# Kernel optimization log

Hardware: AMD Instinct MI355X
Metric: run time of the kernel (lower is better)

## Reference

```python
"""Two layers of a hybrid parallel-branch backbone for a flow-matching generator over latent tokens.

Inputs:
  x      (BATCH, SEQ, D_MODEL)    noisy latent tokens (flattened grid, row = t // GRID_W, col = t % GRID_W)
  c      (BATCH, D_MODEL)         per-sample conditioning vector (timestep + pooled condition)
  ctx    (BATCH, CTX_LEN, D_MODEL) context tokens, an un-noised prefix processed by the same layers
  c_ctx  (D_MODEL,)               learned constant conditioning vector for context tokens
  per-layer weights stacked over DEPTH.
Output:
  (BATCH, SEQ, D_MODEL) latent stream after DEPTH layers.

Each layer: sandwich RMSNorm with adaLN shift/scale/gate, one combined input projection feeding two
parallel token mixers (windowed GQA with sink logits, differential attention), each widened with a SiLU
gate path, projected to D_MODEL, merged by per-channel sigmoid gates, then one output projection.
"""
import math
import jax, jax.numpy as jnp
from jax import lax
import numpy as np

D_MODEL = 2048
BATCH = 2
SEQ = 8192
DEPTH = 2

GRID_W = 64
CTX_LEN = 256
HEAD_DIM = 128
A_Q_HEADS = D_MODEL // HEAD_DIM
A_KV_HEADS = A_Q_HEADS // 4
A_GROUP = A_Q_HEADS // A_KV_HEADS
WINDOW = 128
BLOCK = 128
B_QK_DIM = HEAD_DIM
B_V_DIM = 2 * B_QK_DIM
B_HEADS = D_MODEL // B_V_DIM
A_WIDTH = A_Q_HEADS * HEAD_DIM
A_KV_WIDTH = A_KV_HEADS * HEAD_DIM
B_QK_WIDTH = B_HEADS * 2 * B_QK_DIM
B_WIDTH = B_HEADS * B_V_DIM
KV_SPLITS = (A_KV_WIDTH, A_KV_WIDTH, B_QK_WIDTH, B_WIDTH)
Q_SPLITS = (A_WIDTH, A_WIDTH, B_QK_WIDTH, B_WIDTH, D_MODEL, D_MODEL)
KV_COLS = sum(KV_SPLITS)
Q_COLS = sum(Q_SPLITS)
IN_COLS = KV_COLS + Q_COLS
ROPE_THETA = 10000.0
EPS = 1e-6
NEG = -1e30
ADA_STD = 0.5


def rmsnorm(x, g):
    xf = x.astype(jnp.float32)
    y = xf * lax.rsqrt(jnp.mean(xf * xf, axis=-1, keepdims=True) + EPS)
    return (y * g.astype(jnp.float32)).astype(x.dtype)


def split_cols(p, sizes):
    idx = np.cumsum(sizes)[:-1].tolist()
    return jnp.split(p, idx, axis=-1)


def axial_rope_tables(n_lat):
    rows = n_lat // GRID_W
    r = jnp.repeat(jnp.arange(rows, dtype=jnp.float32), GRID_W)
    col = jnp.tile(jnp.arange(GRID_W, dtype=jnp.float32), rows)
    n_freq = HEAD_DIM // 4
    inv = ROPE_THETA ** (-jnp.arange(n_freq, dtype=jnp.float32) / n_freq)
    ang = jnp.concatenate([r[:, None] * inv, col[:, None] * inv], axis=-1)
    return jnp.cos(ang), jnp.sin(ang)


def apply_rope(x, cos, sin):
    half = x.shape[-1] // 2
    x1, x2 = x[..., :half], x[..., half:]
    c = cos[None, :, None, :].astype(x.dtype)
    s = sin[None, :, None, :].astype(x.dtype)
    return jnp.concatenate([x1 * c - x2 * s, x2 * c + x1 * s], axis=-1)


def adaln(cvec, w, b):
    m = jax.nn.silu(cvec) @ w + b
    return jnp.split(m, 3, axis=-1)


def window_gqa_latent(q, k, v, k_ctx, v_ctx, sink):
    B, S = q.shape[0], q.shape[1]
    C = k_ctx.shape[1]
    nb = S // BLOCK
    scale = HEAD_DIM ** -0.5
    qb = q.reshape(B, nb, BLOCK, A_KV_HEADS, A_GROUP, HEAD_DIM) * scale
    pad = ((0, 0), (BLOCK, BLOCK), (0, 0), (0, 0))
    kb = jnp.pad(k, pad).reshape(B, nb + 2, BLOCK, A_KV_HEADS, HEAD_DIM)
    vb = jnp.pad(v, pad).reshape(B, nb + 2, BLOCK, A_KV_HEADS, HEAD_DIM)
    kw = jnp.concatenate([kb[:, :-2], kb[:, 1:-1], kb[:, 2:]], axis=2)
    vw = jnp.concatenate([vb[:, :-2], vb[:, 1:-1], vb[:, 2:]], axis=2)
    s_loc = jnp.einsum('bnqhgd,bnkhd->bnhgqk', qb, kw).astype(jnp.float32)
    blk = jnp.arange(nb)[:, None, None]
    qpos = blk * BLOCK + jnp.arange(BLOCK)[None, :, None]
    kpos = (blk - 1) * BLOCK + jnp.arange(3 * BLOCK)[None, None, :]
    valid = (kpos >= 0) & (kpos < S) & (jnp.abs(qpos - kpos) <= WINDOW)
    s_loc = jnp.where(valid[None, :, None, None], s_loc, NEG)
    s_ctx = jnp.einsum('bnqhgd,bchd->bnhgqc', qb, k_ctx).astype(jnp.float32)
    s_sink = jnp.broadcast_to(sink.astype(jnp.float32).reshape(1, 1, A_KV_HEADS, A_GROUP, 1, 1),
                              s_ctx.shape[:-1] + (1,))
    p = jax.nn.softmax(jnp.concatenate([s_loc, s_ctx, s_sink], axis=-1), axis=-1)
    p_loc = p[..., :3 * BLOCK].astype(v.dtype)
    p_ctx = p[..., 3 * BLOCK:3 * BLOCK + C].astype(v.dtype)
    o = (jnp.einsum('bnhgqk,bnkhd->bnqhgd', p_loc, vw)
         + jnp.einsum('bnhgqc,bchd->bnqhgd', p_ctx, v_ctx))
    return o.reshape(B, S, A_WIDTH)


def window_gqa_context(q, k, v, sink):
    B, C = q.shape[0], q.shape[1]
    qg = q.reshape(B, C, A_KV_HEADS, A_GROUP, HEAD_DIM) * (HEAD_DIM ** -0.5)
    s = jnp.einsum('bqhgd,bkhd->bhgqk', qg, k).astype(jnp.float32)
    s_sink = jnp.broadcast_to(sink.astype(jnp.float32).reshape(1, A_KV_HEADS, A_GROUP, 1, 1),
                              s.shape[:-1] + (1,))
    p = jax.nn.softmax(jnp.concatenate([s, s_sink], axis=-1), axis=-1)[..., :C].astype(v.dtype)
    o = jnp.einsum('bhgqk,bkhd->bqhgd', p, v)
    return o.reshape(B, C, A_WIDTH)


def diff_attn_latent(q, k_all, v_all, lam):
    B, S = q.shape[0], q.shape[1]
    nb = S // BLOCK
    qb = jnp.moveaxis(q.reshape(B, nb, BLOCK, B_HEADS, 2, B_QK_DIM) * (B_QK_DIM ** -0.5), 1, 0)

    def one_block(qblk):
        s = jnp.einsum('bqhmd,bkhmd->bhmqk', qblk, k_all).astype(jnp.float32)
        p = jax.nn.softmax(s, axis=-1)
        pd = (p[:, :, 0] - lam * p[:, :, 1]).astype(v_all.dtype)
        return jnp.einsum('bhqk,bkhe->bqhe', pd, v_all)

    o = lax.map(one_block, qb)
    return jnp.moveaxis(o, 0, 1).reshape(B, S, B_HEADS, B_V_DIM)


def diff_attn_context(q, k, v, lam):
    s = jnp.einsum('bqhmd,bkhmd->bhmqk', q * (B_QK_DIM ** -0.5), k).astype(jnp.float32)
    p = jax.nn.softmax(s, axis=-1)
    pd = (p[:, :, 0] - lam * p[:, :, 1]).astype(v.dtype)
    return jnp.einsum('bhqk,bkhe->bqhe', pd, v)


def diff_output(o, g_sub, lam_init):
    B, L = o.shape[0], o.shape[1]
    return (rmsnorm(o, g_sub) * (1.0 - lam_init)).reshape(B, L, B_WIDTH)


def branch_merge(o_a, z_a, o_b, z_b, g_a, g_b, wpa, wpb, wo):
    y_a = (o_a * jax.nn.silu(z_a)) @ wpa
    y_b = (o_b * jax.nn.silu(z_b)) @ wpb
    return (jax.nn.sigmoid(g_a) * y_a + jax.nn.sigmoid(g_b) * y_b) @ wo


def setup_inputs(seed: int = 0) -> dict:
    key = jax.random.key(seed)
    ks = jax.random.split(key, 16)
    f32 = jnp.float32
    D = D_MODEL
    nrm = lambda k, shape, s: jax.random.normal(k, shape, f32) * s
    return {
        "x": nrm(ks[0], (BATCH, SEQ, D), 1.0),
        "c": nrm(ks[1], (BATCH, D), 1.0),
        "ctx": nrm(ks[2], (BATCH, CTX_LEN, D), 1.0),
        "c_ctx": nrm(ks[3], (D,), 1.0),
        "w_ada": nrm(ks[4], (DEPTH, D, 3 * D), ADA_STD * D ** -0.5),
        "b_ada": nrm(ks[5], (DEPTH, 3 * D), 0.01),
        "g_pre": 1.0 + nrm(ks[6], (DEPTH, D), 0.02),
        "g_post": 1.0 + nrm(ks[7], (DEPTH, D), 0.02),
        "w_in": nrm(ks[8], (DEPTH, D, IN_COLS), D ** -0.5),
        "sink": nrm(ks[9], (DEPTH, A_Q_HEADS), 1.0),
        "lam_qk": nrm(ks[10], (DEPTH, 4, B_QK_DIM), 0.1),
        "g_subln": 1.0 + nrm(ks[11], (DEPTH, B_V_DIM), 0.02),
        "w_proj_a": nrm(ks[12], (DEPTH, A_WIDTH, D), A_WIDTH ** -0.5),
        "w_proj_b": nrm(ks[13], (DEPTH, B_WIDTH, D), B_WIDTH ** -0.5),
        "w_out": nrm(ks[14], (DEPTH, D, D), D ** -0.5),
    }


def reference(x, c, ctx, c_ctx, w_ada, b_ada, g_pre, g_post, w_in, sink, lam_qk, g_subln,
              w_proj_a, w_proj_b, w_out):
    B, S = x.shape[0], x.shape[1]
    C = ctx.shape[1]
    cos, sin = axial_rope_tables(S)
    for l in range(DEPTH):
        last = l == DEPTH - 1
        lam_init = 0.8 - 0.6 * math.exp(-0.3 * l)
        lq1, lk1, lq2, lk2 = [t.astype(jnp.float32) for t in lam_qk[l]]
        lam = jnp.exp(jnp.sum(lq1 * lk1)) - jnp.exp(jnp.sum(lq2 * lk2)) + lam_init

        sh_x, sc_x, gt_x = adaln(c, w_ada[l], b_ada[l])
        sh_c, sc_c, gt_c = adaln(c_ctx, w_ada[l], b_ada[l])
        hx = rmsnorm(x, g_pre[l]) * (1.0 + sc_x[:, None]) + sh_x[:, None]
        hc = rmsnorm(ctx, g_pre[l]) * (1.0 + sc_c) + sh_c

        px = hx @ w_in[l]
        k_a, v_a, k_b, v_b = split_cols(px[..., :KV_COLS], KV_SPLITS)
        q_a, z_a, q_b, z_b, g_a, g_b = split_cols(px[..., KV_COLS:], Q_SPLITS)
        q_a = apply_rope(q_a.reshape(B, S, A_Q_HEADS, HEAD_DIM), cos, sin)
        k_a = apply_rope(k_a.reshape(B, S, A_KV_HEADS, HEAD_DIM), cos, sin)
        v_a = v_a.reshape(B, S, A_KV_HEADS, HEAD_DIM)
        q_b = apply_rope(q_b.reshape(B, S, 2 * B_HEADS, B_QK_DIM), cos, sin).reshape(B, S, B_HEADS, 2, B_QK_DIM)
        k_b = apply_rope(k_b.reshape(B, S, 2 * B_HEADS, B_QK_DIM), cos, sin).reshape(B, S, B_HEADS, 2, B_QK_DIM)
        v_b = v_b.reshape(B, S, B_HEADS, B_V_DIM)

        pc_kv = hc @ w_in[l][:, :KV_COLS]
        kc_a, vc_a, kc_b, vc_b = split_cols(pc_kv, KV_SPLITS)
        kc_a = kc_a.reshape(B, C, A_KV_HEADS, HEAD_DIM)
        vc_a = vc_a.reshape(B, C, A_KV_HEADS, HEAD_DIM)
        kc_b = kc_b.reshape(B, C, B_HEADS, 2, B_QK_DIM)
        vc_b = vc_b.reshape(B, C, B_HEADS, B_V_DIM)

        o_a = window_gqa_latent(q_a, k_a, v_a, kc_a, vc_a, sink[l])
        k_all = jnp.concatenate([kc_b, k_b], axis=1)
        v_all = jnp.concatenate([vc_b, v_b], axis=1)
        o_b = diff_output(diff_attn_latent(q_b, k_all, v_all, lam), g_subln[l], lam_init)
        out_x = branch_merge(o_a, z_a, o_b, z_b, g_a, g_b, w_proj_a[l], w_proj_b[l], w_out[l])

        if not last:
            pc_q = hc @ w_in[l][:, KV_COLS:]
            qc_a, zc_a, qc_b, zc_b, gc_a, gc_b = split_cols(pc_q, Q_SPLITS)
            oc_a = window_gqa_context(qc_a.reshape(B, C, A_Q_HEADS, HEAD_DIM), kc_a, vc_a, sink[l])
            oc_b = diff_output(diff_attn_context(qc_b.reshape(B, C, B_HEADS, 2, B_QK_DIM), kc_b, vc_b, lam),
                               g_subln[l], lam_init)
            out_c = branch_merge(oc_a, zc_a, oc_b, zc_b, gc_a, gc_b, w_proj_a[l], w_proj_b[l], w_out[l])
            ctx = ctx + gt_c * rmsnorm(out_c, g_post[l])

        x = x + gt_x[:, None] * rmsnorm(out_x, g_post[l])
    return x
```

## Files before the change

### kernel.hip

```cpp
#include <hip/hip_runtime.h>
#include <hip/hip_bf16.h>
#include <hip/hip_cooperative_groups.h>
#include <cstdio>
#include <cstdint>
#include <cmath>
namespace cg = cooperative_groups;

constexpr int DM = 2048, NB = 2, SEQ = 8192, DEPTH = 2, CTX = 256;
constexpr int RPB = CTX + SEQ;
constexpr int MROWS = NB * RPB;
constexpr int INC = 17408;
constexpr int C_KA = 0, C_VA = 512, C_KB = 1024, C_VB = 3072, C_QA = 5120, C_ZA = 7168, C_QB = 9216, C_ZB = 11264, C_GA = 13312, C_GB = 15360;
constexpr float EPS = 1e-6f;

namespace pg8 {
#define PG8_LAS __attribute__((address_space(3)))
typedef unsigned short bf16_t;
typedef short bf16x8 __attribute__((ext_vector_type(8)));
typedef float f32x4 __attribute__((ext_vector_type(4)));
typedef unsigned u32x4 __attribute__((ext_vector_type(4)));
constexpr int BM = 256, BK = 64, HALF = 128, HTB = HALF * BK * 2  , STAGE_BYTES = 8 * HTB, NXCD = 8, WGM = 8;

__host__ __device__ __forceinline__ int lds_byte(int r, int c) { const int st = (r >> 4) * 2 + (c >> 5), rr = r & 15, cc = c & 31, ob = rr * 64 + cc * 2; return st * 1024 + (ob ^ (((ob >> 9) & 1) << 5)); }
__host__ __device__ __forceinline__ void stage_rc(int b, int& R, int& C) { const int st = b / 1024, sb = b % 1024, swz = sb ^ (((sb >> 9) & 1) << 5); R = (st >> 1) * 16 + swz / 64; C = (st & 1) * 32 + (swz % 64) / 2; }
// ... 304 lines not shown
}
__device__ __forceinline__ void pv_d0(f32x16* o, int vb, bf16x8 pa0, bf16x8 pa1, bf16x8 pa2, bf16x8 pa3) {
  pv_one<0>(o[0], vb, pa0, pa1, pa2, pa3); pv_one<1>(o[1], vb, pa0, pa1, pa2, pa3); pv_one<2>(o[2], vb, pa0, pa1, pa2, pa3); pv_one<3>(o[3], vb, pa0, pa1, pa2, pa3);
}

__device__ __forceinline__ void band_mask(f32x16& p0, f32x16& p1, int dq  , int hi) {
#pragma unroll
  for (int r = 0; r < 16; ++r) { const int d = dq - crow(r, hi);
    if ((unsigned)(d + 128) > 256u) p0[r] = -1e30f;
    if ((unsigned)(d + 96) > 256u) p1[r] = -1e30f; }
}
template <bool MASK>
__device__ __forceinline__ void attn_body(const bf16* __restrict__ Qb, const bf16* __restrict__ Kh, const bf16* __restrict__ Vh,
                                          bf16* __restrict__ Ob, int NT, int NCT, int lo, int qpos0, float sinkl2, char* lds) {
  using St = Stage<bf16>;
  int tid_ = threadIdx.x; asm volatile("" : "+v"(tid_));
  const int tid = tid_, wid = tid >> 6, lane = tid & 63, r32 = lane & 31, hi = lane >> 5;
  bf16* V_lds = (bf16*)lds; bf16* K_lds = (bf16*)(lds + 2 * SHM_V);
  float* ws = (float*)(lds + 2 * SHM_V + 2 * SHM_K) + wid * 64; float* li_l = ws; float* al_l = ws + 32;
  float m_reg = -1e30f, l_reg = 0; f32x16 o[4] = {}; bf16x8 qr[8];
  const bf16* Qw = Qb + (long)(wid * QBLK + r32) * LDQ + hi * 8;
#pragma unroll
  for (int d0 = 0; d0 < 8; ++d0) qr[d0] = St::ld8(Qw + d0 * 16);
  const int sr = tid >> 4, sc = (tid & 15) * 8, vst0 = v_st(sr, sc), vst1 = v_st(32 + sr, sc);
  const int vb0 = (int)(uintptr_t)V_lds + v_rd_base(lane);
  const int qi = qpos0 + wid * QBLK + r32;
  struct { typename St::T vs0, vs1, ks0, ks1; } sr_[SDEPTH];
#define TROW(j) (64 * (j) + ((j) >= NCT ? lo : 0))
#define SLOAD(i, k0) do { const long k0_ = (k0); sr_[i].vs0 = St::ld8(&Vh[(k0_ + sr) * LDK + sc]); sr_[i].vs1 = St::ld8(&Vh[(k0_ + 32 + sr) * LDK + sc]); \
    sr_[i].ks0 = St::ld8(&Kh[(k0_ + sr) * LDK + sc]); sr_[i].ks1 = St::ld8(&Kh[(k0_ + 32 + sr) * LDK + sc]); } while (0)
#define SWRITE(b, i) do { *(bf16x8*)((char*)V_lds + (b) * SHM_V + vst0) = St::tobf(sr_[i].vs0);          \
    *(bf16x8*)((char*)V_lds + (b) * SHM_V + vst1) = St::tobf(sr_[i].vs1); int kc = sc * 2;               \
    *(bf16x8*)((char*)K_lds + (b) * SHM_K + KSWZ(sr, kc)) = St::tobf(sr_[i].ks0);                       \
    *(bf16x8*)((char*)K_lds + (b) * SHM_K + KSWZ(32 + sr, kc)) = St::tobf(sr_[i].ks1); } while (0)
#define SWAIT() do { if constexpr (SDEPTH == 2) asm volatile("s_waitcnt vmcnt(4)" ::: "memory"); else asm volatile("s_waitcnt vmcnt(0)" ::: "memory"); } while (0)
#define RESC(a) do { if (__any((a) < 1.f)) { if (hi == 0) al_l[r32] = (a); asm volatile("s_waitcnt lgkmcnt(0)" ::: "memory"); \
    for (int d = 0; d < 4; ++d) for (int r = 0; r < 16; ++r) o[d][r] *= al_l[crow(r, hi)]; } } while (0)
#define AMASK(P0, P1, j) do { if constexpr (MASK) { if ((j) >= NCT) band_mask(P0, P1, qi - (lo + 64 * ((j) - NCT)), hi); } } while (0)
  f32x16 pA0, pA1, pB0, pB1; float mnA, mnB, alA, alB; bf16x8 pa0, pa1, pa2, pa3;
  constexpr int SE = 0, SO = SDEPTH - 1;
  SLOAD(SE, TROW(0)); asm volatile("s_waitcnt vmcnt(0)" ::: "memory"); SWRITE(0, SE); __syncthreads();
  qkt(pA0, pA1, K_lds, qr, r32, hi); AMASK(pA0, pA1, 0); partialSM(pA0, pA1, m_reg, mnA, alA);
  SLOAD(SO, TROW(1)); if constexpr (SDEPTH == 2) { if (2 < NT) SLOAD(SE, TROW(2)); }
  SWAIT(); SWRITE(1, SO); __syncthreads();
  for (int j = 1; j + 1 < NT; j += 2) {
    SBAR(); qkt(pB0, pB1, (bf16*)((char*)K_lds + SHM_K), qr, r32, hi); AMASK(pB0, pB1, j);
    finishSM(pA0, pA1, alA, l_reg, pa0, pa1, pa2, pa3); SBAR();
    SLOAD(SO, TROW(j + SDEPTH)); SBAR();
    pv_d0(o, vb0, pa0, pa1, pa2, pa3); partialSM(pB0, pB1, m_reg, mnB, alB);
    __syncthreads(); SWAIT(); SWRITE(0, SE);
    RESC(alB); __syncthreads();
    SBAR(); qkt(pA0, pA1, K_lds, qr, r32, hi); AMASK(pA0, pA1, j + 1);
    finishSM(pB0, pB1, alB, l_reg, pa0, pa1, pa2, pa3); SBAR();
    if (SDEPTH == 1 || j + 3 < NT) SLOAD(SE, TROW(j + 1 + SDEPTH)); SBAR();
    pv_d0(o, vb0 + (int)SHM_V, pa0, pa1, pa2, pa3); partialSM(pA0, pA1, m_reg, mnA, alA);
    __syncthreads(); SWAIT(); SWRITE(1, SO);
    RESC(alA); __syncthreads();
  }
  SBAR(); qkt(pB0, pB1, (bf16*)((char*)K_lds + SHM_K), qr, r32, hi); AMASK(pB0, pB1, NT - 1);
  finishSM(pA0, pA1, alA, l_reg, pa0, pa1, pa2, pa3); SBAR();
  pv_d0(o, vb0, pa0, pa1, pa2, pa3); partialSM(pB0, pB1, m_reg, mnB, alB);
  __syncthreads(); RESC(alB);
  finishSM(pB0, pB1, alB, l_reg, pa0, pa1, pa2, pa3); SBAR();
  pv_d0(o, vb0 + (int)SHM_V, pa0, pa1, pa2, pa3);
  l_reg += __builtin_amdgcn_exp2f(sinkl2 - m_reg * (SCALE * 1.4426950408889634f));
  if (hi == 0) li_l[r32] = l_reg; asm volatile("s_waitcnt lgkmcnt(0)" ::: "memory");
  float rli[16];
#pragma unroll
  for (int r = 0; r < 16; ++r) rli[r] = __builtin_amdgcn_rcpf(li_l[crow(r, hi)]);
  bf16* Ow = Ob + (long)(wid * QBLK) * LDO;
#pragma unroll
  for (int r = 0; r < 16; ++r) { int orow = crow(r, hi);
    for (int d0 = 0; d0 < 4; ++d0) { const float v = o[d0][r] * rli[r]; const unsigned u = __builtin_bit_cast(unsigned, v);
      Ow[(long)orow * LDO + d0 * 32 + r32] = (bf16)((u + 0x7fffu + ((u >> 16) & 1u)) >> 16); } }
  __syncthreads();
#undef TROW
#undef SLOAD
#undef SWRITE
#undef SWAIT
#undef RESC
#undef AMASK
}

#define ATT_LAS __attribute__((address_space(3)))
__device__ __forceinline__ void attn_body_v256(const bf16* __restrict__ Qb, const bf16* __restrict__ Kh, const bf16* __restrict__ Vh,
                                               bf16* __restrict__ Ob, int NT, ATT_LAS unsigned char* ldsl) {
  using St = Stage<bf16>;
  int tid_ = threadIdx.x; asm volatile("" : "+v"(tid_));
  const int tid = tid_, wid = __builtin_amdgcn_readfirstlane(tid >> 6), lane = tid & 63, r32 = lane & 31, hi = lane >> 5;
  char* lds = (char*)ldsl;
  char* V_lds = lds; char* K_lds = lds + 65536;
  float* ws = (float*)(lds + 98304) + wid * 64; float* li_l = ws; float* al_l = ws + 32;
  float m_reg = -1e30f, l_reg = 0; f32x16 o[8] = {}; bf16x8 qr[8];
  const bf16* Qw = Qb + (long)(wid * QBLK + r32) * LDQ + hi * 8;
#pragma unroll
  for (int d0 = 0; d0 < 8; ++d0) qr[d0] = St::ld8(Qw + d0 * 16);
  unsigned offK0, offV0;
  { const int row = wid * 4 + (lane >> 4), colB = ((lane & 15) * 16) ^ ((row & 7) << 4); offK0 = (unsigned)row * (LDK * 2) + (unsigned)colB;
    const int sub = wid * 2 + (lane >> 5), kkhi = sub >> 2, cblk = sub & 3, within = (lane & 31) * 16, kk = kkhi * 8 + (within >> 6);
    const int k = (kk & ~0xC) | ((kk & 4) << 1) | ((kk & 8) >> 1), c = cblk * 32 + ((within & 63) >> 1);
    offV0 = (unsigned)k * (LDK * 2) + (unsigned)c * 2; }
  const int vb0 = (int)(uintptr_t)V_lds + v_rd_base(lane);
#define DMA_TILE(j, buf) do { const char* kb_ = (const char*)Kh + (size_t)(j) * (64 * LDK * 2) + offK0; const char* vb_ = (const char*)Vh + (size_t)(j) * (64 * LDK * 2) + offV0; \
    _Pragma("unroll") for (int i_ = 0; i_ < 2; ++i_) __builtin_amdgcn_global_load_lds((const unsigned*)(kb_ + i_ * (32 * LDK * 2)), (ATT_LAS unsigned*)(ldsl + 65536 + (buf) * 16384 + (i_ * 8 + wid) * 1024), 16, 0, 0); \
    _Pragma("unroll") for (int i_ = 0; i_ < 4; ++i_) __builtin_amdgcn_global_load_lds((const unsigned*)(vb_ + (i_ & 1) * (32 * LDK * 2) + (i_ >> 1) * 256), (ATT_LAS unsigned*)(ldsl + (buf) * 32768 + (i_ * 8 + wid) * 1024), 16, 0, 0); } while (0)
#define RESC8(a) do { if (__any((a) < 1.f)) { if (hi == 0) al_l[r32] = (a); asm volatile("s_waitcnt lgkmcnt(0)" ::: "memory"); \
    for (int d = 0; d < 8; ++d) for (int r = 0; r < 16; ++r) o[d][r] *= al_l[crow(r, hi)]; } } while (0)
#define TILE_SYNC() do { asm volatile("s_waitcnt vmcnt(0)" ::: "memory"); __builtin_amdgcn_s_barrier(); asm volatile("" ::: "memory"); } while (0)
  f32x16 p0, p1; float mn, al; bf16x8 pa0, pa1, pa2, pa3;
#pragma unroll
  for (int d0 = 0; d0 < 8; ++d0) asm volatile("" : "+v"(qr[d0]));
  DMA_TILE(0, 0);
  for (int j = 0; j < NT; j += 2) {
    TILE_SYNC(); DMA_TILE(j + 1, 1);
    qkt(p0, p1, (const bf16*)K_lds, qr, r32, hi); partialSM(p0, p1, m_reg, mn, al); RESC8(al); finishSM(p0, p1, al, l_reg, pa0, pa1, pa2, pa3); SBAR();
    pv_d0(o, vb0, pa0, pa1, pa2, pa3); pv_d0(o + 4, vb0 + 16384, pa0, pa1, pa2, pa3);
    TILE_SYNC(); if (j + 2 < NT) DMA_TILE(j + 2, 0);
    qkt(p0, p1, (const bf16*)(K_lds + 16384), qr, r32, hi); partialSM(p0, p1, m_reg, mn, al); RESC8(al); finishSM(p0, p1, al, l_reg, pa0, pa1, pa2, pa3); SBAR();
    pv_d0(o, vb0 + 32768, pa0, pa1, pa2, pa3); pv_d0(o + 4, vb0 + 32768 + 16384, pa0, pa1, pa2, pa3);
  }
  if (hi == 0) li_l[r32] = l_reg; asm volatile("s_waitcnt lgkmcnt(0)" ::: "memory");
  float rli[16];
#pragma unroll
  for (int r = 0; r < 16; ++r) rli[r] = __builtin_amdgcn_rcpf(li_l[crow(r, hi)]);
  bf16* Ow = Ob + (long)(wid * QBLK) * LDO;
#pragma unroll
  for (int r = 0; r < 16; ++r) { int orow = crow(r, hi);
#pragma unroll
    for (int d0 = 0; d0 < 8; ++d0) { const float v = o[d0][r] * rli[r]; const unsigned u = __builtin_bit_cast(unsigned, v);
      Ow[(long)orow * LDO + d0 * 32 + r32] = (bf16)((u + 0x7fffu + ((u >> 16) & 1u)) >> 16); } }
#undef DMA_TILE
#undef RESC8
#undef TILE_SYNC
}
}

constexpr size_t MiB = 1u << 20;
constexpr size_t SLOT = (size_t)MROWS * DM * 2;
constexpr size_t WS_MOD = 0;
constexpr size_t WS_BAR = 1 * MiB, WS_BAR_BYTES = 16384;
constexpr size_t WS_COS = 2 * MiB, WS_SIN = 4 * MiB;
constexpr size_t WS_CTX1 = 6 * MiB;
constexpr size_t WS_WINT = 16 * MiB;
constexpr size_t WS_WPT = WS_WINT + 68 * MiB;
constexpr size_t WS_PX = WS_WPT + 48 * MiB;
constexpr size_t WS_S0 = WS_PX + (size_t)MROWS * INC * 2;
constexpr size_t WS_END = WS_S0 + 5 * SLOT;
static_assert(WS_END <= 4ull * DEPTH * DM * INC * 4, "workspace map exceeds the guaranteed 4x largest tensor");

constexpr int NWAVES = 8;
constexpr int LDS_BYTES = 147456;

#define GAS __attribute__((address_space(1)))
#define LAS __attribute__((address_space(3)))
typedef unsigned short bf16;
typedef unsigned v4u __attribute__((ext_vector_type(4)));
typedef unsigned v2u __attribute__((ext_vector_type(2)));
typedef float f32x4 __attribute__((ext_vector_type(4)));
#define LDS_WAIT() asm volatile("s_waitcnt lgkmcnt(0)" ::: "memory")
__device__ __forceinline__ unsigned f2bf(float f) { unsigned u = __builtin_bit_cast(unsigned, f); return (u + 0x7fffu + ((u >> 16) & 1u)) >> 16; }
__device__ __forceinline__ unsigned pk2(float lo, float hi) { return f2bf(lo) | (f2bf(hi) << 16); }
__device__ __forceinline__ float bflo(unsigned w) { return __builtin_bit_cast(float, w << 16); }
__device__ __forceinline__ float bfhi(unsigned w) { return __builtin_bit_cast(float, w & 0xffff0000u); }
__device__ __forceinline__ float siluf(float x) { return x / (1.f + __expf(-x)); }
__device__ __forceinline__ float sigmf(float x) { return 1.f / (1.f + __expf(-x)); }

struct Frame {
    LAS unsigned char* lds;
    int vcu, G;
    const float *x, *c, *ctx, *c_ctx, *w_ada, *b_ada, *g_pre, *g_post, *w_in, *sink, *lam_qk, *g_subln, *w_pa, *w_pb, *w_out;
    float* out; unsigned char* ws;
};

#define XB_TMO      128
#define XB_XCNT(j)  (256  + 64 * (j))
#define XB_XSUB(j)  (1280 + 64 * (j))
#define XB_XGEN(j)  (2304 + 64 * (j))
#define XB_TOP      3328
#define XB_TOPGEN   3392
#define XCD_BAR_WORDS 3456
#define XB_SPIN_CAP (1u << 18)

__device__ __forceinline__ unsigned xb_ld(unsigned* p)              { return __hip_atomic_load(p, __ATOMIC_RELAXED, __HIP_MEMORY_SCOPE_AGENT); }
__device__ __forceinline__ unsigned xb_add(unsigned* p, unsigned v) { return __hip_atomic_fetch_add(p, v, __ATOMIC_RELAXED, __HIP_MEMORY_SCOPE_AGENT); }
__device__ __forceinline__ unsigned xb_xcc_id() { return (unsigned)__builtin_amdgcn_s_getreg((3 << 11) | 20) & 0xFu; }
#define XB_SPIN(cond, bar) do { unsigned _sp = 0; while (cond) { __builtin_amdgcn_s_sleep(1); \
    if ((++_sp & 255u) == 0u) { if (xb_ld(&(bar)[XB_TMO])) break; if (_sp > XB_SPIN_CAP) { atomicAdd(&(bar)[XB_TMO], 1u); break; } } } } while (0)

struct XcdBarrier {
    unsigned* bar; unsigned x;
    volatile LAS unsigned* st;
};

__device__ __forceinline__ XcdBarrier xcd_barrier_post(unsigned* bar, volatile LAS unsigned* st) {
    XcdBarrier b; b.bar = bar; b.x = xb_xcc_id(); b.st = st;
    if (threadIdx.x == 0) (void)xb_add(&bar[XB_XCNT(b.x)], 1u);
    return b;
}
__device__ __forceinline__ void xcd_barrier_complete(unsigned* bar, unsigned x, unsigned& nloc, unsigned& nx) {
    const unsigned G = gridDim.x * gridDim.y * gridDim.z;
    unsigned sum, cnt, mine, sp = 0u;
    for (;;) {
        sum = 0u; cnt = 0u; mine = 0u;
#pragma unroll
        for (unsigned j = 0; j < 16; ++j) { const unsigned c = xb_ld(&bar[XB_XCNT(j)]); sum += c; cnt += (c > 0u) ? 1u : 0u; mine = (j == x) ? c : mine; }
        if (sum == G) break;
        __builtin_amdgcn_s_sleep(1);
        if ((++sp & 255u) == 0u) { if (xb_ld(&bar[XB_TMO])) break; if (sp > XB_SPIN_CAP) { atomicAdd(&bar[XB_TMO], 1u); break; } }
    }
    nloc = mine > 0u ? mine : 1u; nx = cnt > 0u ? cnt : 1u;
}

__device__ __forceinline__ void xcd_barrier(const XcdBarrier& b) {
    asm volatile("s_waitcnt vmcnt(0)" ::: "memory");
    __syncthreads();
    if (threadIdx.x == 0) {
        unsigned* bar = b.bar;
        __builtin_amdgcn_s_waitcnt(0);
        unsigned nloc = b.st[0], nx = b.st[1];
        if (nloc == 0u) { xcd_barrier_complete(bar, b.x, nloc, nx); b.st[0] = nloc; b.st[1] = nx; }
        const unsigned old = xb_add(&bar[XB_XSUB(b.x)], 1u);
        const unsigned gen = old / nloc;
        if (old + 1u == (gen + 1u) * nloc) {
            __builtin_amdgcn_fence(__ATOMIC_RELEASE, "agent");
            asm volatile("s_waitcnt vmcnt(0)" ::: "memory");
            const unsigned og = xb_add(&bar[XB_TOP], 1u);
            const unsigned tg = og / nx;
            if (og + 1u == (tg + 1u) * nx) xb_add(&bar[XB_TOPGEN], 1u);
            else XB_SPIN(xb_ld(&bar[XB_TOPGEN]) == tg, bar);
            __builtin_amdgcn_fence(__ATOMIC_ACQUIRE, "agent");
            xb_add(&bar[XB_XGEN(b.x)], 1u);
            asm volatile("s_waitcnt vmcnt(0)" ::: "memory");
        } else {
            XB_SPIN(xb_ld(&bar[XB_XGEN(b.x)]) == gen, bar);
            __builtin_amdgcn_fence(__ATOMIC_ACQUIRE, "agent");
            asm volatile("s_waitcnt vmcnt(0)" ::: "memory");
        }
    }
    __syncthreads();
}

#define FRESH_IDS int tid_ = threadIdx.x; asm volatile("" : "+v"(tid_)); const int tid = tid_, lane = tid & 63, wave = __builtin_amdgcn_readfirstlane(tid >> 6); (void)lane; (void)wave;

__device__ __forceinline__ float wave_sum(float v) {
#pragma unroll
    for (int o = 1; o < 64; o <<= 1) v += __shfl_xor(v, o);
    return v;
}
__device__ __forceinline__ void p0_transpose_item(const float* W, int K, int N, bf16* WT, int row_off, LAS float* scr, int item, int lane) {
    const int nblk = N / 32, kb = item / nblk, nb = item % nblk, k0 = 64 * kb, n0 = 32 * nb;
#pragma unroll 8
    for (int i = 0; i < 32; ++i) { const int kk = 2 * i + (lane >> 5); scr[kk * 33 + (lane & 31)] = W[(size_t)(k0 + kk) * N + n0 + (lane & 31)]; }
    LDS_WAIT(); asm volatile("" ::: "memory");
    const int c = lane & 7;
#pragma unroll
    for (int j = 0; j < 4; ++j) { const int n = (lane >> 3) + 8 * j; const LAS float* s = scr + (8 * c) * 33 + n;
        v4u o; o.x = pk2(s[0 * 33], s[1 * 33]); o.y = pk2(s[2 * 33], s[3 * 33]); o.z = pk2(s[4 * 33], s[5 * 33]); o.w = pk2(s[6 * 33], s[7 * 33]);
        *(GAS v4u*)(WT + (size_t)(row_off + n0 + n) * K + k0 + 8 * c) = o; }
    LDS_WAIT(); asm volatile("" ::: "memory");
}

#define GW_LOOP(var, n) for (int var = F.vcu * NWAVES + wave; var < (n); var += F.G * NWAVES)

__device__ __forceinline__ int win_row_off(int n0) {
    const int tile = n0 >> 8; const bool rope = tile < 2 || (tile >= 4 && tile < 12) || (tile >= 20 && tile < 28) || (tile >= 36 && tile < 44);
    if (!rope) return 0;
    const int w = n0 & 255, hsel = w >> 7, half = (w >> 6) & 1, i = w & 63;
    return (half * 128 + hsel * 64 + i) - w;
}
__device__ __forceinline__ void ph_prologue(Frame& F) {
    FRESH_IDS
    for (int ait = F.vcu; ait < 192; ait += F.G) {
        const int l = ait / 96, n0 = (ait % 96) * 64;
        LAS float* sv = (LAS float*)F.lds;
        LAS float* red = (LAS float*)(F.lds + 32768);
        for (int k = tid; k < DM; k += NWAVES * 64) { sv[k] = siluf(F.c[k]); sv[DM + k] = siluf(F.c[DM + k]); sv[2 * DM + k] = siluf(F.c_ctx[k]); }
        __syncthreads();
        const float* W = F.w_ada + (size_t)l * DM * 6144 + n0 + lane;
        float a0 = 0.f, a1 = 0.f, a2 = 0.f;
        const int kb = wave * 256;
#pragma unroll 8
        for (int k = 0; k < 256; ++k) { const float w = W[(size_t)(kb + k) * 6144]; a0 += sv[kb + k] * w; a1 += sv[DM + kb + k] * w; a2 += sv[2 * DM + kb + k] * w; }
        red[(wave * 3 + 0) * 64 + lane] = a0; red[(wave * 3 + 1) * 64 + lane] = a1; red[(wave * 3 + 2) * 64 + lane] = a2;
        __syncthreads();
        if (wave < 3) { float s = 0.f;
#pragma unroll
            for (int w = 0; w < 8; ++w) s += red[(w * 3 + wave) * 64 + lane];
            float* mod = (float*)(F.ws + WS_MOD);
            mod[(size_t)(l * 3 + wave) * 6144 + n0 + lane] = s + F.b_ada[(size_t)l * 6144 + n0 + lane]; }
        __syncthreads();
    }
    { float* ct = (float*)(F.ws + WS_COS); float* st = (float*)(F.ws + WS_SIN);
      for (int i = (F.vcu * NWAVES * 64) + tid; i < SEQ * 64; i += F.G * NWAVES * 64) {
          const int t = i >> 6, j = i & 63, f = j & 31; const float pos = (float)((j < 32) ? (t >> 6) : (t & 63));
          const float inv = expf(-(float)f * (9.210340371976184f / 32.f)); const float ang = pos * inv;
          ct[i] = cosf(ang); st[i] = sinf(ang); } }
    LAS float* scr = (LAS float*)(F.lds + wave * 16384);
    constexpr int I_IN = (DM / 64) * (INC / 32), I_P = (DM / 64) * (DM / 32);
    bf16* WinT = (bf16*)(F.ws + WS_WINT); bf16* WpT = (bf16*)(F.ws + WS_WPT);
    GW_LOOP(it, I_IN + 6 * I_P) {
        if (it < I_IN) { p0_transpose_item(F.w_in, DM, INC, WinT, win_row_off(32 * (it % (INC / 32))), scr, it, lane); continue; }
        const int r = it - I_IN, mi = r / I_P, ii = r % I_P, l = mi / 3, w = mi % 3;
        const float* W = (w == 0 ? F.w_pa : (w == 1 ? F.w_pb : F.w_out)) + (size_t)l * DM * DM;
        p0_transpose_item(W, DM, DM, WpT + (size_t)mi * DM * DM, 0, scr, ii, lane);
    }
}

__device__ __forceinline__ void ph_hnorm(Frame& F, int l, const float* xcur, const float* ctxcur) {
    FRESH_IDS
    bf16* H = (bf16*)(F.ws + WS_S0);
    const float* gp = F.g_pre + (size_t)l * DM;
    GW_LOOP(row, MROWS) {
        const int b = row / RPB, rr = row % RPB; const float* src; int v;
        if (rr < CTX) { src = ctxcur + (size_t)(b * CTX + rr) * DM; v = 2; } else { src = xcur + (size_t)(b * SEQ + rr - CTX) * DM; v = b; }
        const float* md = (const float*)(F.ws + WS_MOD) + (size_t)(l * 3 + v) * 6144;
        f32x4 xv[8]; float s = 0.f;
#pragma unroll
        for (int j = 0; j < 8; ++j) { xv[j] = ((const f32x4*)src)[lane + 64 * j]; s += (xv[j].x * xv[j].x + xv[j].y * xv[j].y) + (xv[j].z * xv[j].z + xv[j].w * xv[j].w); }
        const float rs = rsqrtf(wave_sum(s) * (1.f / DM) + EPS);
#pragma unroll
        for (int j = 0; j < 8; ++j) { const int q = lane + 64 * j;
            const f32x4 g = ((const f32x4*)gp)[q], sh = ((const f32x4*)md)[q], sc = ((const f32x4*)(md + DM))[q];
            const f32x4 y = (xv[j] * rs) * g * (sc + 1.f) + sh;
            v2u o; o.x = pk2(y.x, y.y); o.y = pk2(y.z, y.w);
            *(v2u*)(H + (size_t)row * DM + 4 * q) = o; }
    }
}

__device__ __forceinline__ void ph_rope(Frame& F) {
    FRESH_IDS
    bf16* PX = (bf16*)(F.ws + WS_PX);
    const float* ct = (const float*)(F.ws + WS_COS); const float* st = (const float*)(F.ws + WS_SIN);
    const unsigned total = (unsigned)NB * SEQ * 52 * 8;
    for (unsigned idx = (unsigned)(F.vcu * NWAVES * 64 + tid); idx < total; idx += (unsigned)(F.G * NWAVES * 64)) {
        const unsigned ch = idx & 7, hr = idx >> 3, hh = hr % 52, rowL = hr / 52, b = rowL / SEQ, t = rowL % SEQ;
        const int col = (hh < 4) ? (C_KA + hh * 128) : (hh < 20) ? (C_KB + (hh - 4) * 128) : (hh < 36) ? (C_QA + (hh - 20) * 128) : (C_QB + (hh - 36) * 128);
        bf16* p = PX + (size_t)(b * RPB + CTX + t) * INC + col + ch * 8;
        const v4u x1 = *(const v4u*)p, x2 = *(const v4u*)(p + 64);
        const f32x4 c0 = *(const f32x4*)(ct + t * 64 + ch * 8), c1 = *(const f32x4*)(ct + t * 64 + ch * 8 + 4);
        const f32x4 s0 = *(const f32x4*)(st + t * 64 + ch * 8), s1 = *(const f32x4*)(st + t * 64 + ch * 8 + 4);
        v4u y1, y2;
#define ROPE2(W, CA, SA, CB, SB) { const float a0 = bflo(x1.W), a1 = bfhi(x1.W), b0 = bflo(x2.W), b1 = bfhi(x2.W); \
            y1.W = pk2(a0 * CA - b0 * SA, a1 * CB - b1 * SB); y2.W = pk2(b0 * CA + a0 * SA, b1 * CB + a1 * SB); }
        ROPE2(x, c0.x, s0.x, c0.y, s0.y) ROPE2(y, c0.z, s0.z, c0.w, s0.w) ROPE2(z, c1.x, s1.x, c1.y, s1.y) ROPE2(w, c1.z, s1.z, c1.w, s1.w)
#undef ROPE2
        *(v4u*)p = y1; *(v4u*)(p + 64) = y2;
    }
}

__device__ __forceinline__ void ph_convert_win(Frame& F, int l) {
    FRESH_IDS
    LAS float* scr = (LAS float*)(F.lds + wave * 16384);
    constexpr int I_IN = (DM / 64) * (INC / 32);
    bf16* WinT = (bf16*)(F.ws + WS_WINT);
    GW_LOOP(it, I_IN) p0_transpose_item(F.w_in + (size_t)l * DM * INC, DM, INC, WinT, win_row_off(32 * (it % (INC / 32))), scr, it, lane);
}

__device__ __forceinline__ void ph_attn(Frame& F, int l, char* lds) {
    const att::bf16* PX = (const att::bf16*)(F.ws + WS_PX);
    att::bf16* OA = (att::bf16*)(F.ws + WS_S0);
    att::bf16* OB0 = (att::bf16*)(F.ws + WS_S0 + SLOT);
    const float NINF = -INFINITY;
    const int nB = 1024, nA = 1024, nC = (l == 0) ? 64 : 0;
    for (int u = F.vcu; u < nB + nA + nC; u += F.G) {
// ... 45 lines not shown
        for (int j = 0; j < 8; ++j) { const int c = 4 * (lane + 64 * j);
            const v2u oa = *(const v2u*)(OA + ro + c), za = *(const v2u*)(PX + rp + C_ZA + c);
            v2u o; o.x = pk2(bflo(oa.x) * siluf(bflo(za.x)), bfhi(oa.x) * siluf(bfhi(za.x))); o.y = pk2(bflo(oa.y) * siluf(bflo(za.y)), bfhi(oa.y) * siluf(bfhi(za.y)));
            *(v2u*)(GA + ro + c) = o; }
#pragma unroll
        for (int j = 0; j < 8; ++j) { const int c = 256 * j + 4 * lane;
            const v2u o0 = *(const v2u*)(OB0 + ro + c), o1 = *(const v2u*)(OB1 + ro + c), zb = *(const v2u*)(PX + rp + C_ZB + c);
            f32x4 d; d.x = bflo(o0.x) - lam * bflo(o1.x); d.y = bfhi(o0.x) - lam * bfhi(o1.x); d.z = bflo(o0.y) - lam * bflo(o1.y); d.w = bfhi(o0.y) - lam * bfhi(o1.y);
            const float ss = wave_sum((d.x * d.x + d.y * d.y) + (d.z * d.z + d.w * d.w));
            const float rs = rsqrtf(ss * (1.f / 256.f) + EPS);
            const f32x4 y = d * rs * gs;
            v2u o; o.x = pk2(y.x * siluf(bflo(zb.x)), y.y * siluf(bfhi(zb.x))); o.y = pk2(y.z * siluf(bflo(zb.y)), y.w * siluf(bfhi(zb.y)));
            *(v2u*)(GB + ro + c) = o; }
    }
}

__device__ __forceinline__ void ph_merge(Frame& F, int l) {
    FRESH_IDS
    const bf16* PX = (const bf16*)(F.ws + WS_PX);
    const bf16* YA = (const bf16*)(F.ws + WS_S0); const bf16* YB = (const bf16*)(F.ws + WS_S0 + SLOT); bf16* MG = (bf16*)(F.ws + WS_S0 + 2 * SLOT);
    const unsigned total = (unsigned)MROWS * (DM / 8);
    for (unsigned i = (unsigned)(F.vcu * NWAVES * 64 + tid); i < total; i += (unsigned)(F.G * NWAVES * 64)) {
        const unsigned row = i >> 8, c = (i & 255) * 8;
        if (l != 0 && (row % RPB) < CTX) continue;
        const v4u ya = *(const v4u*)(YA + (size_t)row * DM + c), yb = *(const v4u*)(YB + (size_t)row * DM + c);
        const v4u ga = *(const v4u*)(PX + (size_t)row * INC + C_GA + c), gb = *(const v4u*)(PX + (size_t)row * INC + C_GB + c);
        v4u o;
#define MRG(W) o.W = pk2(sigmf(bflo(ga.W)) * bflo(ya.W) + sigmf(bflo(gb.W)) * bflo(yb.W), sigmf(bfhi(ga.W)) * bfhi(ya.W) + sigmf(bfhi(gb.W)) * bfhi(yb.W));
        MRG(x) MRG(y) MRG(z) MRG(w)
#undef MRG
        *(v4u*)(MG + (size_t)row * DM + c) = o;
    }
}

__device__ __forceinline__ void ph_res(Frame& F, int l, const float* xcur, const float* ctxcur) {
    FRESH_IDS
    const bf16* OX = (const bf16*)(F.ws + WS_S0 + 3 * SLOT);
    bf16* H = (bf16*)(F.ws + WS_S0);
    const float* gp = F.g_post + (size_t)l * DM;
    const bool nxt = (l + 1 < DEPTH);
    const float* gpn = F.g_pre + (size_t)(l + 1) * DM;
    GW_LOOP(row, MROWS) {
        const int b = row / RPB, rr = row % RPB; const float* src; float* dst; int v;
        if (rr < CTX) { if (!nxt) continue; src = ctxcur + (size_t)(b * CTX + rr) * DM; dst = nullptr; v = 2; }
        else { src = xcur + (size_t)(b * SEQ + rr - CTX) * DM; dst = F.out + (size_t)(b * SEQ + rr - CTX) * DM; v = b; }
        const float* gt = (const float*)(F.ws + WS_MOD) + (size_t)(l * 3 + v) * 6144 + 2 * DM;
        f32x4 ov[8]; float s = 0.f;
#pragma unroll
        for (int j = 0; j < 8; ++j) { const v2u w = *(const v2u*)(OX + (size_t)row * DM + 4 * (lane + 64 * j));
            ov[j] = (f32x4){bflo(w.x), bfhi(w.x), bflo(w.y), bfhi(w.y)}; s += (ov[j].x * ov[j].x + ov[j].y * ov[j].y) + (ov[j].z * ov[j].z + ov[j].w * ov[j].w); }
        const float rs = rsqrtf(wave_sum(s) * (1.f / DM) + EPS);
        float s2 = 0.f;
#pragma unroll
        for (int j = 0; j < 8; ++j) { const int q = lane + 64 * j;
            const f32x4 g = ((const f32x4*)gp)[q], gate = ((const f32x4*)gt)[q], xr = ((const f32x4*)src)[q];
            ov[j] = xr + gate * ((ov[j] * rs) * g);
            if (dst) ((f32x4*)dst)[q] = ov[j];
            s2 += (ov[j].x * ov[j].x + ov[j].y * ov[j].y) + (ov[j].z * ov[j].z + ov[j].w * ov[j].w); }
        if (nxt) {
            const float* md = (const float*)(F.ws + WS_MOD) + (size_t)((l + 1) * 3 + v) * 6144;
            const float rs2 = rsqrtf(wave_sum(s2) * (1.f / DM) + EPS);
#pragma unroll
            for (int j = 0; j < 8; ++j) { const int q = lane + 64 * j;
                const f32x4 g = ((const f32x4*)gpn)[q], sh = ((const f32x4*)md)[q], sc = ((const f32x4*)(md + DM))[q];
                const f32x4 y = (ov[j] * rs2) * g * (sc + 1.f) + sh;
                v2u o; o.x = pk2(y.x, y.y); o.y = pk2(y.z, y.w);
                *(v2u*)(H + (size_t)row * DM + 4 * q) = o; }
        }
    }
}

__device__ __forceinline__ void run_gemm_in(Frame& F, const bf16* A, const bf16* Bt, bf16* O) {
    pg8::Gemm g{A, Bt, MROWS, INC, DM}; pg8::RowSkipOrder S; S.init(INC, F.G, (int)blockIdx.x, false);
    pg8::EpiRope E{O, INC, (const float*)(F.ws + WS_COS), (const float*)(F.ws + WS_SIN)};
    pg8::gemm_phase<pg8::EpiRope, pg8::RowSkipOrder, true, true>(F.lds, g, S, E);
}
__device__ __forceinline__ void run_gemm_skip(Frame& F, const bf16* A, const bf16* Bt, bf16* O, bool skip) {
    pg8::Gemm g{A, Bt, MROWS, DM, DM}; pg8::RowSkipOrder S; S.init(DM, F.G, (int)blockIdx.x, skip);
    pg8::EpiBf16 E{O, DM};
    pg8::gemm_phase<pg8::EpiBf16, pg8::RowSkipOrder, true, true>(F.lds, g, S, E);
}
template <bool ADD>
__device__ __forceinline__ void run_gemm_gate(Frame& F, const bf16* A, const bf16* Bt, bf16* O, const bf16* T, const bf16* G, bool skip) {
    pg8::Gemm g{A, Bt, MROWS, DM, DM}; pg8::RowSkipOrder S; S.init(DM, F.G, (int)blockIdx.x, skip);
    pg8::EpiGate<ADD> E{O, T, G, DM, INC};
    pg8::gemm_phase<pg8::EpiGate<ADD>, pg8::RowSkipOrder, true, true>(F.lds, g, S, E);
}

struct Args { const float* in[15]; float* out; unsigned char* ws; };
__global__ void __launch_bounds__(NWAVES * 64, 2) fwd_mega(Args args) {
    extern __shared__ __attribute__((aligned(16))) unsigned char lds[];
    cg::grid_group grid = cg::this_grid();
    Frame F;
    F.lds = (LAS unsigned char*)lds;
    F.G = gridDim.x; { const int bx = blockIdx.x; F.vcu = (F.G % 8 == 0) ? (bx % 8) * (F.G / 8) + bx / 8 : bx; }
    F.x = args.in[0]; F.c = args.in[1]; F.ctx = args.in[2]; F.c_ctx = args.in[3]; F.w_ada = args.in[4]; F.b_ada = args.in[5]; F.g_pre = args.in[6]; F.g_post = args.in[7];
    F.w_in = args.in[8]; F.sink = args.in[9]; F.lam_qk = args.in[10]; F.g_subln = args.in[11]; F.w_pa = args.in[12]; F.w_pb = args.in[13]; F.w_out = args.in[14];
    F.out = args.out; F.ws = args.ws;
    volatile LAS unsigned* MISC = (volatile LAS unsigned*)(F.lds + 131072 + 320);
    if (threadIdx.x < 32) MISC[threadIdx.x] = 0u;
    __syncthreads();
    const XcdBarrier bar = xcd_barrier_post((unsigned*)(F.ws + WS_BAR), MISC + 8);
    bf16* WinT = (bf16*)(F.ws + WS_WINT); bf16* WpT = (bf16*)(F.ws + WS_WPT); bf16* PX = (bf16*)(F.ws + WS_PX);
    bf16* S0 = (bf16*)(F.ws + WS_S0); bf16* S1 = (bf16*)(F.ws + WS_S0 + SLOT); bf16* S2 = (bf16*)(F.ws + WS_S0 + 2 * SLOT); bf16* S3 = (bf16*)(F.ws + WS_S0 + 3 * SLOT); bf16* S4 = (bf16*)(F.ws + WS_S0 + 4 * SLOT);

    ph_prologue(F);
    grid.sync();
#pragma unroll 1
    for (int l = 0; l < DEPTH; ++l) {
        const float* xcur = (l == 0) ? F.x : F.out;
        const float* ctxcur = (l == 0) ? F.ctx : (const float*)(F.ws + WS_CTX1);
        if (l == 0) { ph_hnorm(F, l, xcur, ctxcur); xcd_barrier(bar); }
        run_gemm_in(F, S0, WinT, PX);
        xcd_barrier(bar);
        ph_attn(F, l, (char*)lds);
        xcd_barrier(bar);
        ph_post(F, l);
        if (l + 1 < DEPTH) ph_convert_win(F, l + 1);
        xcd_barrier(bar);
        run_gemm_gate<false>(F, S3, WpT + (size_t)(l * 3 + 0) * DM * DM, S0, S0, PX + C_GA, l != 0);
        run_gemm_gate<true>(F, S4, WpT + (size_t)(l * 3 + 1) * DM * DM, S2, S0, PX + C_GB, l != 0);
        xcd_barrier(bar);
        run_gemm_skip(F, S2, WpT + (size_t)(l * 3 + 2) * DM * DM, S3, l != 0);
        xcd_barrier(bar);
        ph_res(F, l, xcur, ctxcur);
        if (l + 1 < DEPTH) xcd_barrier(bar);
    }
}

extern "C" void kernel_launch(void* const* d_in, const int* in_sizes, int n_in, void* d_out, int out_size, void* d_ws, size_t ws_size, hipStream_t stream) {
    static int grid = 0;
    if (grid == 0) {
        if (n_in != 15 || out_size != NB * SEQ * DM || ws_size < WS_END) { fprintf(stderr, "kernel_launch: unexpected shapes: n_in %d out %d ws %zu (need %zu)\n", n_in, out_size, ws_size, (size_t)WS_END); grid = -1; return; }
        int dev = 0, cus = 0, per_cu = 0;
        if (hipGetDevice(&dev) != hipSuccess || hipDeviceGetAttribute(&cus, hipDeviceAttributeMultiprocessorCount, dev) != hipSuccess) { grid = -1; return; }
        if (hipFuncSetAttribute((const void*)fwd_mega, hipFuncAttributeMaxDynamicSharedMemorySize, LDS_BYTES) != hipSuccess) { fprintf(stderr, "kernel_launch: hipFuncSetAttribute failed\n"); grid = -1; return; }
        if (hipOccupancyMaxActiveBlocksPerMultiprocessor(&per_cu, (const void*)fwd_mega, NWAVES * 64, LDS_BYTES) != hipSuccess || per_cu < 1) { fprintf(stderr, "kernel_launch: occupancy query says %d\n", per_cu); per_cu = 1; }
        (void)hipGetLastError();
        grid = cus * per_cu;
    }
    if (grid < 0) return;
    if (hipMemsetAsync((char*)d_ws + WS_BAR, 0, WS_BAR_BYTES, stream) != hipSuccess) { fprintf(stderr, "kernel_launch: memset of the barrier words failed\n"); return; }
    Args a{};
    for (int i = 0; i < 15; ++i) a.in[i] = (const float*)d_in[i];
    a.out = (float*)d_out; a.ws = (unsigned char*)d_ws;
    void* kargs[] = {&a};
    hipError_t e = hipLaunchCooperativeKernel((const void*)fwd_mega, dim3(grid), dim3(NWAVES * 64), kargs, LDS_BYTES, stream);
    if (e != hipSuccess) fprintf(stderr, "kernel_launch: cooperative launch failed: %s (grid %d)\n", hipGetErrorString(e), grid);
}
```

Measured before the change: 7.542 ms.

## Software-pipeline attention LDS reads with MFMAs and reorder gate GEMM scheduling

Replaces the QK^T and PV inner loops in the 256-wide attention body with explicitly pipelined versions that issue LDS reads ahead of MFMAs using lgkmcnt waits and scheduling barriers. Raises wave priority for half the waves during the attention loop. Also fully unrolls small prologue loops, rotates the tile order of the second gate GEMM, and inserts a grid barrier between the two gate GEMMs. The extra barrier adds synchronization cost, while the pipelining aims to hide LDS latency behind matrix work.

```diff
diff --git a/kernel.hip b/kernel.hip
--- a/kernel.hip
+++ b/kernel.hip
@@ -410,6 +410,56 @@
 #undef AMASK
 }
 
+template <int OFF> __device__ __forceinline__ bf16x8 k_read(int addr) { bf16x8 r; asm volatile("ds_read_b128 %0, %1 offset:%2" : "=&v"(r) : "v"(addr), "i"(OFF) : "memory"); return r; }
+__device__ __forceinline__ void qkt_pipe(f32x16& p0, f32x16& p1, const bf16* Ks, const bf16x8* qr, int r32, int hi) {
+  p0 = f32x16{}; p1 = f32x16{};
+  const int kb = (int)(uintptr_t)Ks + r32 * 256, sw = (r32 & 7) << 4;
+  const int e0 = kb + ((0 * 32 + hi * 16) ^ sw), e1 = kb + ((1 * 32 + hi * 16) ^ sw), e2 = kb + ((2 * 32 + hi * 16) ^ sw), e3 = kb + ((3 * 32 + hi * 16) ^ sw);
+  bf16x8 a0, a1, b0, b1;
+#define LGK(n) do { asm volatile("s_waitcnt lgkmcnt(" #n ")" ::: "memory"); SBAR(); } while (0)
+#define MM(A0, A1, d) do { p0 = __builtin_amdgcn_mfma_f32_32x32x16_bf16(A0, qr[d], p0, 0, 0, 0); p1 = __builtin_amdgcn_mfma_f32_32x32x16_bf16(A1, qr[d], p1, 0, 0, 0); SBAR(); } while (0)
+  a0 = k_read<0>(e0); a1 = k_read<8192>(e0); b0 = k_read<0>(e1); b1 = k_read<8192>(e1);
+  LGK(2); MM(a0, a1, 0); a0 = k_read<0>(e2); a1 = k_read<8192>(e2);
+  LGK(2); MM(b0, b1, 1); b0 = k_read<0>(e3); b1 = k_read<8192>(e3);
+  LGK(2); MM(a0, a1, 2); a0 = k_read<128>(e0); a1 = k_read<8320>(e0);
+  LGK(2); MM(b0, b1, 3); b0 = k_read<128>(e1); b1 = k_read<8320>(e1);
+  LGK(2); MM(a0, a1, 4); a0 = k_read<128>(e2); a1 = k_read<8320>(e2);
+  LGK(2); MM(b0, b1, 5); b0 = k_read<128>(e3); b1 = k_read<8320>(e3);
+  LGK(2); MM(a0, a1, 6);
+  LGK(0); MM(b0, b1, 7);
+#undef LGK
+#undef MM
+}
+struct VFr { s16x4 l0, h0, l1, h1, l2, h2, l3, h3; };
+template <int DB> __device__ __forceinline__ void pv_ld(VFr& f, int vb) {
+  constexpr int I = (DB >> 2) * 16384, D0 = DB & 3;
+  f.l0 = tr_read<I + v_rd_off(D0, 0, 0)>(vb); f.h0 = tr_read<I + v_rd_off(D0, 0, 1)>(vb); f.l1 = tr_read<I + v_rd_off(D0, 1, 0)>(vb); f.h1 = tr_read<I + v_rd_off(D0, 1, 1)>(vb);
+  f.l2 = tr_read<I + v_rd_off(D0, 2, 0)>(vb); f.h2 = tr_read<I + v_rd_off(D0, 2, 1)>(vb); f.l3 = tr_read<I + v_rd_off(D0, 3, 0)>(vb); f.h3 = tr_read<I + v_rd_off(D0, 3, 1)>(vb);
+}
+__device__ __forceinline__ void pv_mm(f32x16& od, const VFr& f, bf16x8 pa0, bf16x8 pa1, bf16x8 pa2, bf16x8 pa3) {
+#define PK(L, H) (bf16x8){L[0], L[1], L[2], L[3], H[0], H[1], H[2], H[3]}
+  od = __builtin_amdgcn_mfma_f32_32x32x16_bf16(pa0, PK(f.l0, f.h0), od, 0, 0, 0);
+  od = __builtin_amdgcn_mfma_f32_32x32x16_bf16(pa1, PK(f.l1, f.h1), od, 0, 0, 0);
+  od = __builtin_amdgcn_mfma_f32_32x32x16_bf16(pa2, PK(f.l2, f.h2), od, 0, 0, 0);
+  od = __builtin_amdgcn_mfma_f32_32x32x16_bf16(pa3, PK(f.l3, f.h3), od, 0, 0, 0);
+#undef PK
+}
+__device__ __forceinline__ void pv_all(f32x16* o, int vb, bf16x8 pa0, bf16x8 pa1, bf16x8 pa2, bf16x8 pa3) {
+  VFr fa, fb;
+#define W8() do { asm volatile("s_waitcnt lgkmcnt(8)" ::: "memory"); SBAR(); } while (0)
+#define W0() do { asm volatile("s_waitcnt lgkmcnt(0)" ::: "memory"); SBAR(); } while (0)
+  pv_ld<0>(fa, vb);
+  pv_ld<1>(fb, vb); W8(); pv_mm(o[0], fa, pa0, pa1, pa2, pa3); SBAR();
+  pv_ld<2>(fa, vb); W8(); pv_mm(o[1], fb, pa0, pa1, pa2, pa3); SBAR();
+  pv_ld<3>(fb, vb); W8(); pv_mm(o[2], fa, pa0, pa1, pa2, pa3); SBAR();
+  pv_ld<4>(fa, vb); W8(); pv_mm(o[3], fb, pa0, pa1, pa2, pa3); SBAR();
+  pv_ld<5>(fb, vb); W8(); pv_mm(o[4], fa, pa0, pa1, pa2, pa3); SBAR();
+  pv_ld<6>(fa, vb); W8(); pv_mm(o[5], fb, pa0, pa1, pa2, pa3); SBAR();
+  pv_ld<7>(fb, vb); W8(); pv_mm(o[6], fa, pa0, pa1, pa2, pa3); SBAR();
+  W0(); pv_mm(o[7], fb, pa0, pa1, pa2, pa3);
+#undef W8
+#undef W0
+}
 #define ATT_LAS __attribute__((address_space(3)))
 __device__ __forceinline__ void attn_body_v256(const bf16* __restrict__ Qb, const bf16* __restrict__ Kh, const bf16* __restrict__ Vh,
                                                bf16* __restrict__ Ob, int NT, ATT_LAS unsigned char* ldsl) {
@@ -438,15 +488,17 @@
   f32x16 p0, p1; float mn, al; bf16x8 pa0, pa1, pa2, pa3;
 #pragma unroll
   for (int d0 = 0; d0 < 8; ++d0) asm volatile("" : "+v"(qr[d0]));
+  if (wid >= 4) __builtin_amdgcn_s_setprio(2);
   DMA_TILE(0, 0);
   for (int j = 0; j < NT; j += 2) {
     TILE_SYNC(); DMA_TILE(j + 1, 1);
-    qkt(p0, p1, (const bf16*)K_lds, qr, r32, hi); partialSM(p0, p1, m_reg, mn, al); RESC8(al); finishSM(p0, p1, al, l_reg, pa0, pa1, pa2, pa3); SBAR();
-    pv_d0(o, vb0, pa0, pa1, pa2, pa3); pv_d0(o + 4, vb0 + 16384, pa0, pa1, pa2, pa3);
+    qkt_pipe(p0, p1, (const bf16*)K_lds, qr, r32, hi); partialSM(p0, p1, m_reg, mn, al); RESC8(al); finishSM(p0, p1, al, l_reg, pa0, pa1, pa2, pa3); SBAR();
+    pv_all(o, vb0, pa0, pa1, pa2, pa3);
     TILE_SYNC(); if (j + 2 < NT) DMA_TILE(j + 2, 0);
-    qkt(p0, p1, (const bf16*)(K_lds + 16384), qr, r32, hi); partialSM(p0, p1, m_reg, mn, al); RESC8(al); finishSM(p0, p1, al, l_reg, pa0, pa1, pa2, pa3); SBAR();
-    pv_d0(o, vb0 + 32768, pa0, pa1, pa2, pa3); pv_d0(o + 4, vb0 + 32768 + 16384, pa0, pa1, pa2, pa3);
+    qkt_pipe(p0, p1, (const bf16*)(K_lds + 16384), qr, r32, hi); partialSM(p0, p1, m_reg, mn, al); RESC8(al); finishSM(p0, p1, al, l_reg, pa0, pa1, pa2, pa3); SBAR();
+    pv_all(o, vb0 + 32768, pa0, pa1, pa2, pa3);
   }
+  __builtin_amdgcn_s_setprio(0);
   if (hi == 0) li_l[r32] = l_reg; asm volatile("s_waitcnt lgkmcnt(0)" ::: "memory");
   float rli[16];
 #pragma unroll
@@ -577,7 +629,7 @@
 }
 __device__ __forceinline__ void p0_transpose_item(const float* W, int K, int N, bf16* WT, int row_off, LAS float* scr, int item, int lane) {
     const int nblk = N / 32, kb = item / nblk, nb = item % nblk, k0 = 64 * kb, n0 = 32 * nb;
-#pragma unroll 8
+#pragma unroll
     for (int i = 0; i < 32; ++i) { const int kk = 2 * i + (lane >> 5); scr[kk * 33 + (lane & 31)] = W[(size_t)(k0 + kk) * N + n0 + (lane & 31)]; }
     LDS_WAIT(); asm volatile("" ::: "memory");
     const int c = lane & 7;
@@ -607,7 +659,7 @@
         const float* W = F.w_ada + (size_t)l * DM * 6144 + n0 + lane;
         float a0 = 0.f, a1 = 0.f, a2 = 0.f;
         const int kb = wave * 256;
-#pragma unroll 8
+#pragma unroll 32
         for (int k = 0; k < 256; ++k) { const float w = W[(size_t)(kb + k) * 6144]; a0 += sv[kb + k] * w; a1 += sv[DM + kb + k] * w; a2 += sv[2 * DM + kb + k] * w; }
         red[(wave * 3 + 0) * 64 + lane] = a0; red[(wave * 3 + 1) * 64 + lane] = a1; red[(wave * 3 + 2) * 64 + lane] = a2;
         __syncthreads();
@@ -819,7 +871,8 @@
 }
 template <bool ADD>
 __device__ __forceinline__ void run_gemm_gate(Frame& F, const bf16* A, const bf16* Bt, bf16* O, const bf16* T, const bf16* G, bool skip) {
-    pg8::Gemm g{A, Bt, MROWS, DM, DM}; pg8::RowSkipOrder S; S.init(DM, F.G, (int)blockIdx.x, skip);
+    const int cid = ADD ? (int)((blockIdx.x + F.G / 2) % F.G) : (int)blockIdx.x;
+    pg8::Gemm g{A, Bt, MROWS, DM, DM}; pg8::RowSkipOrder S; S.init(DM, F.G, cid, skip);
     pg8::EpiGate<ADD> E{O, T, G, DM, INC};
     pg8::gemm_phase<pg8::EpiGate<ADD>, pg8::RowSkipOrder, true, true>(F.lds, g, S, E);
 }
@@ -856,6 +909,7 @@
         if (l + 1 < DEPTH) ph_convert_win(F, l + 1);
         xcd_barrier(bar);
         run_gemm_gate<false>(F, S3, WpT + (size_t)(l * 3 + 0) * DM * DM, S0, S0, PX + C_GA, l != 0);
+        xcd_barrier(bar);
         run_gemm_gate<true>(F, S4, WpT + (size_t)(l * 3 + 1) * DM * DM, S2, S0, PX + C_GB, l != 0);
         xcd_barrier(bar);
         run_gemm_skip(F, S2, WpT + (size_t)(l * 3 + 2) * DM * DM, S3, l != 0);
```

New measurement: 7.395 ms. Within noise of the previous version (-1.9%).
